# Optimization experiments

Hardware: AMD Instinct MI355X
Metric: run time of the kernel (lower is better)

The kernel has to match this reference:

```python
import jax, jax.numpy as jnp
from jax import lax

D_MODEL = 1024
BATCH = 8
SEQ = 2048
DEPTH = 1
DEC_BATCH = 16
DEC_SEQ = 16
PAST_LEN = 2048

CHUNK = 64
EPS = 1e-6
LRU_WIDTH = 512
LRU_BLOCKS = 8
LRU_BLOCK_DIM = LRU_WIDTH // LRU_BLOCKS
CONV_W = 4
LRU_C = 8.0
N_HEADS = 8
N_KV_HEADS = 2
HEAD_DIM = 64
GQ = N_HEADS // N_KV_HEADS
ATTN_WIDTH = N_HEADS * HEAD_DIM
KV_WIDTH = N_KV_HEADS * HEAD_DIM
WINDOW = 128
WINDOW_CHUNKS = WINDOW // CHUNK
MIX_WIDTH = LRU_WIDTH + ATTN_WIDTH
IN_WIDTH = 2 * LRU_WIDTH + ATTN_WIDTH + 2 * KV_WIDTH
PEER_HEADS = 8
N_KEYS = 128
N_EXPERTS = N_KEYS * N_KEYS
PEER_TOPK = 16
D_QUERY = 256
D_HALF = D_QUERY // 2
PEER_BLOCK = 128


def rmsnorm(x, g):
    xf = x.astype(jnp.float32)
    xf = xf * lax.rsqrt(jnp.mean(xf * xf, axis=-1, keepdims=True) + EPS)
    return xf.astype(x.dtype) * g


def project_inputs(xn, w_in, q_g, k_g):
    B, T, _ = xn.shape
    z = xn @ w_in
    o1 = LRU_WIDTH
    o2 = o1 + LRU_WIDTH
    o3 = o2 + ATTN_WIDTH
    o4 = o3 + KV_WIDTH
    u = z[..., :o1]
    gate = z[..., o1:o2]
    q = rmsnorm(z[..., o2:o3].reshape(B, T, N_HEADS, HEAD_DIM), q_g)
    k = rmsnorm(z[..., o3:o4].reshape(B, T, N_KV_HEADS, HEAD_DIM), k_g)
    v = z[..., o4:].reshape(B, T, N_KV_HEADS, HEAD_DIM)
    return u, gate, q, k, v


def causal_conv(u, buf, w, b):
    T = u.shape[1]
    full = jnp.concatenate([buf, u], axis=1)
    out = b + sum(full[:, j:j + T] * w[j] for j in range(CONV_W))
    return out, full[:, -(CONV_W - 1):]


def rg_lru(xc, h0, wa, ba, wi, bi, lam):
    B, T, _ = xc.shape
    xb = xc.reshape(B, T, LRU_BLOCKS, LRU_BLOCK_DIM)
    r = jax.nn.sigmoid(jnp.einsum('btnd,nde->btne', xb, wa).reshape(B, T, LRU_WIDTH) + ba)
    ig = jax.nn.sigmoid(jnp.einsum('btnd,nde->btne', xb, wi).reshape(B, T, LRU_WIDTH) + bi)
    log_a = -LRU_C * r.astype(jnp.float32) * jax.nn.softplus(-lam.astype(jnp.float32))
    a = jnp.exp(log_a)
    drive = jnp.sqrt(-jnp.expm1(2.0 * log_a)) * (ig * xc).astype(jnp.float32)

    def combine(lhs, rhs):
        return (lhs[0] * rhs[0], rhs[0] * lhs[1] + rhs[1])

    a_cum, h = lax.associative_scan(combine, (a, drive), axis=1)
    h = h + a_cum * h0.astype(jnp.float32)[:, None, :]
    return h.astype(xc.dtype), h[:, -1].astype(h0.dtype)


def recurrent_group(u, gate, conv_buf, h0, conv_w, conv_b, wa, ba, wi, bi, lam):
    xc, new_buf = causal_conv(u, conv_buf, conv_w, conv_b)
    h, h_last = rg_lru(xc, h0, wa, ba, wi, bi, lam)
    return h * jax.nn.gelu(gate), new_buf, h_last


def sink_softmax(s, sink_b):
    m = jnp.maximum(jnp.max(s, axis=-1, keepdims=True), sink_b)
    p = jnp.exp(s - m)
    return p / (jnp.sum(p, axis=-1, keepdims=True) + jnp.exp(sink_b - m))


def attention_prompt(q, k, v, sinks):
    B, S = q.shape[:2]
    NC = S // CHUNK
    KB = (WINDOW_CHUNKS + 1) * CHUNK
    qc = q.reshape(B, NC, CHUNK, N_KV_HEADS, GQ, HEAD_DIM)

    def band(t):
        tc = t.reshape(B, NC, CHUNK, N_KV_HEADS, HEAD_DIM)
        tp = jnp.concatenate([jnp.zeros_like(tc[:, :WINDOW_CHUNKS]), tc], axis=1)
        return jnp.concatenate([tp[:, j:j + NC] for j in range(WINDOW_CHUNKS + 1)], axis=2)

    kb, vb = band(k), band(v)
    key_chunk = jnp.arange(NC)[:, None] - WINDOW_CHUNKS + jnp.arange(KB)[None, :] // CHUNK
    valid = (key_chunk >= 0)[None, :, None, None, None, :]
    s = jnp.einsum('bncgrd,bnkgd->bngrck', qc, kb).astype(jnp.float32) * (HEAD_DIM ** -0.5)
    s = jnp.where(valid, s, -jnp.inf)
    sink_b = sinks.astype(jnp.float32).reshape(N_KV_HEADS, GQ)[None, None, :, :, None, None]
    p = sink_softmax(s, sink_b).astype(v.dtype)
    o = jnp.einsum('bngrck,bnkgd->bncgrd', p, vb).reshape(B, S, ATTN_WIDTH)
    return o, k[:, -WINDOW:], v[:, -WINDOW:]


def attention_sample(q, k, v, cache_k, cache_v, sinks):
    B, T = q.shape[:2]
    kf = jnp.concatenate([cache_k, k], axis=1)
    vf = jnp.concatenate([cache_v, v], axis=1)
    qg = q.reshape(B, T, N_KV_HEADS, GQ, HEAD_DIM)
    s = jnp.einsum('btgrd,bkgd->bgrtk', qg, kf).astype(jnp.float32) * (HEAD_DIM ** -0.5)
    sink_b = sinks.astype(jnp.float32).reshape(N_KV_HEADS, GQ)[None, :, :, None, None]
    p = sink_softmax(s, sink_b).astype(v.dtype)
    o = jnp.einsum('bgrtk,bkgd->btgrd', p, vf).reshape(B, T, ATTN_WIDTH)
    return o, kf[:, -WINDOW:], vf[:, -WINDOW:]


def merge_groups(x, lru_out, attn_out, g_lru, g_attn, w_out):
    cat = jnp.concatenate([rmsnorm(lru_out, g_lru), rmsnorm(attn_out, g_attn)], axis=-1)
    return x + cat @ w_out


def peer(xn, w_query, sub_keys1, sub_keys2, expert_u, expert_v):
    T = xn.shape[0]
    q = (xn @ w_query).reshape(T, PEER_HEADS, 2, D_HALF)
    s1 = jnp.einsum('thd,kd->thk', q[:, :, 0], sub_keys1).astype(jnp.float32)
    s2 = jnp.einsum('thd,kd->thk', q[:, :, 1], sub_keys2).astype(jnp.float32)
    v1, i1 = lax.top_k(s1, PEER_TOPK)
    v2, i2 = lax.top_k(s2, PEER_TOPK)
    cand_s = (v1[..., :, None] + v2[..., None, :]).reshape(T, PEER_HEADS, PEER_TOPK * PEER_TOPK)
    cand_i = (i1[..., :, None] * N_KEYS + i2[..., None, :]).reshape(T, PEER_HEADS, PEER_TOPK * PEER_TOPK)
    top_s, top_pos = lax.top_k(cand_s, PEER_TOPK)
    idx = jnp.take_along_axis(cand_i, top_pos, axis=-1)
    gates = jax.nn.softmax(top_s, axis=-1)
    u = expert_u[idx]
    act = jax.nn.gelu(jnp.einsum('thkd,td->thk', u, xn).astype(jnp.float32))
    return jnp.einsum('thk,thkd->td', (gates * act).astype(xn.dtype), expert_v[idx])


def setup_inputs(seed: int = 0) -> dict:
    key = jax.random.key(seed)
    ks = jax.random.split(key, 32)
    f = jnp.float32
    nrm = lambda k, shape, sc: jax.random.normal(k, shape, f) * sc
    cache_win = min(WINDOW, PAST_LEN)
    a8 = jax.random.uniform(ks[12], (DEPTH, LRU_WIDTH), f, minval=0.9, maxval=0.999)
    a_base = a8 ** (1.0 / LRU_C)
    lam = jnp.log(a_base) - jnp.log1p(-a_base)
    return {
        "x_prompt": nrm(ks[0], (BATCH, SEQ, D_MODEL), 1.0),
        "x_sample": nrm(ks[1], (DEC_BATCH, DEC_SEQ, D_MODEL), 1.0),
        "cache_attn_k": nrm(ks[2], (DEPTH, DEC_BATCH, cache_win, N_KV_HEADS, HEAD_DIM), 1.0),
        "cache_attn_v": nrm(ks[3], (DEPTH, DEC_BATCH, cache_win, N_KV_HEADS, HEAD_DIM), 1.0),
        "state_conv": nrm(ks[4], (DEPTH, DEC_BATCH, CONV_W - 1, LRU_WIDTH), 1.0),
        "state_lru": nrm(ks[5], (DEPTH, DEC_BATCH, LRU_WIDTH), 0.5),
        "ln1_g": 1.0 + nrm(ks[6], (DEPTH, D_MODEL), 0.02),
        "w_in": nrm(ks[7], (DEPTH, D_MODEL, IN_WIDTH), D_MODEL ** -0.5),
        "conv_w": nrm(ks[8], (DEPTH, CONV_W, LRU_WIDTH), CONV_W ** -0.5),
        "conv_b": nrm(ks[9], (DEPTH, LRU_WIDTH), 0.01),
        "lru_wa": nrm(ks[10], (DEPTH, LRU_BLOCKS, LRU_BLOCK_DIM, LRU_BLOCK_DIM), LRU_BLOCK_DIM ** -0.5),
        "lru_ba": nrm(ks[11], (DEPTH, LRU_WIDTH), 0.01),
        "lru_wi": nrm(ks[13], (DEPTH, LRU_BLOCKS, LRU_BLOCK_DIM, LRU_BLOCK_DIM), LRU_BLOCK_DIM ** -0.5),
        "lru_bi": nrm(ks[14], (DEPTH, LRU_WIDTH), 0.01),
        "lru_lambda": lam,
        "q_norm_g": 1.0 + nrm(ks[15], (DEPTH, HEAD_DIM), 0.02),
        "k_norm_g": 1.0 + nrm(ks[16], (DEPTH, HEAD_DIM), 0.02),
        "attn_sinks": nrm(ks[17], (DEPTH, N_HEADS), 0.5),
        "g_lru_out": 1.0 + nrm(ks[18], (DEPTH, LRU_WIDTH), 0.02),
        "g_attn_out": 1.0 + nrm(ks[19], (DEPTH, ATTN_WIDTH), 0.02),
        "w_out": nrm(ks[20], (DEPTH, MIX_WIDTH, D_MODEL), MIX_WIDTH ** -0.5),
        "ln2_g": 1.0 + nrm(ks[21], (DEPTH, D_MODEL), 0.02),
        "peer_w_query": nrm(ks[22], (DEPTH, D_MODEL, PEER_HEADS * D_QUERY), D_MODEL ** -0.5),
        "peer_sub_keys1": nrm(ks[23], (DEPTH, N_KEYS, D_HALF), D_HALF ** -0.5),
        "peer_sub_keys2": nrm(ks[24], (DEPTH, N_KEYS, D_HALF), D_HALF ** -0.5),
        "peer_u": nrm(ks[25], (DEPTH, N_EXPERTS, D_MODEL), D_MODEL ** -0.5),
        "peer_v": nrm(ks[26], (DEPTH, N_EXPERTS, D_MODEL), 0.1),
    }


def reference(x_prompt, x_sample, cache_attn_k, cache_attn_v, state_conv, state_lru,
              ln1_g, w_in, conv_w, conv_b, lru_wa, lru_ba, lru_wi, lru_bi, lru_lambda,
              q_norm_g, k_norm_g, attn_sinks, g_lru_out, g_attn_out, w_out, ln2_g,
              peer_w_query, peer_sub_keys1, peer_sub_keys2, peer_u, peer_v):
    y_p, y_s = x_prompt, x_sample
    Bp, Sp = y_p.shape[:2]
    Bs, Ts = y_s.shape[:2]
    nk_p, nv_p, nc_p, nh_p = [], [], [], []
    nk_s, nv_s, nc_s, nh_s = [], [], [], []
    for l in range(DEPTH):
        lru_args = (conv_w[l], conv_b[l], lru_wa[l], lru_ba[l], lru_wi[l], lru_bi[l], lru_lambda[l])
        peer_args = (peer_w_query[l], peer_sub_keys1[l], peer_sub_keys2[l], peer_u[l], peer_v[l])

        u, gate, q, k, v = project_inputs(rmsnorm(y_p, ln1_g[l]), w_in[l], q_norm_g[l], k_norm_g[l])
        zero_buf = jnp.zeros((Bp, CONV_W - 1, LRU_WIDTH), y_p.dtype)
        zero_h = jnp.zeros((Bp, LRU_WIDTH), y_p.dtype)
        lru_out, cbuf, h_last = recurrent_group(u, gate, zero_buf, zero_h, *lru_args)
        attn_out, kbuf, vbuf = attention_prompt(q, k, v, attn_sinks[l])
        y_p = merge_groups(y_p, lru_out, attn_out, g_lru_out[l], g_attn_out[l], w_out[l])
        xn2 = rmsnorm(y_p, ln2_g[l]).reshape(-1, PEER_BLOCK, D_MODEL)
        ffn = lax.map(lambda blk: peer(blk, *peer_args), xn2)
        y_p = y_p + ffn.reshape(Bp, Sp, D_MODEL)
        nk_p.append(kbuf); nv_p.append(vbuf); nc_p.append(cbuf); nh_p.append(h_last)

        u, gate, q, k, v = project_inputs(rmsnorm(y_s, ln1_g[l]), w_in[l], q_norm_g[l], k_norm_g[l])
        lru_out, cbuf, h_last = recurrent_group(u, gate, state_conv[l], state_lru[l], *lru_args)
        attn_out, kbuf, vbuf = attention_sample(q, k, v, cache_attn_k[l], cache_attn_v[l], attn_sinks[l])
        y_s = merge_groups(y_s, lru_out, attn_out, g_lru_out[l], g_attn_out[l], w_out[l])
        xn2 = rmsnorm(y_s, ln2_g[l]).reshape(Bs * Ts, D_MODEL)
        y_s = y_s + peer(xn2, *peer_args).reshape(Bs, Ts, D_MODEL)
        nk_s.append(kbuf); nv_s.append(vbuf); nc_s.append(cbuf); nh_s.append(h_last)

    return (y_p, y_s,
            jnp.stack(nk_p), jnp.stack(nv_p), jnp.stack(nc_p), jnp.stack(nh_p),
            jnp.stack(nk_s), jnp.stack(nv_s), jnp.stack(nc_s), jnp.stack(nh_s))
```

## Files before the change

### kernel.hip

```cpp
#include <hip/hip_runtime.h>
#include <hip/hip_cooperative_groups.h>
#include <cstdio>
namespace cg = cooperative_groups;

#define DI __device__ __forceinline__
typedef __bf16 bf2_t __attribute__((ext_vector_type(2)));
typedef float fl2_t __attribute__((ext_vector_type(2)));
typedef short bf16x8 __attribute__((ext_vector_type(8)));
typedef float f32x16 __attribute__((ext_vector_type(16)));
typedef unsigned short u16;
typedef unsigned u32x4 __attribute__((ext_vector_type(4)));
#define MFMA32(a, b, c) __builtin_amdgcn_mfma_f32_32x32x16_bf16((a), (b), (c), 0, 0, 0)

constexpr int TP = 16384, TS = 256, TT = 16640;
constexpr float EPS = 1e-6f;
constexpr float USCALE = 512.0f, VSCALE = 64.0f;

constexpr size_t O_Y = 0;
constexpr size_t O_KP = 17039360, O_VP = 17170432, O_CONVP = 17301504, O_LRUP = 17313792;
constexpr size_t O_KS = 17317888, O_VS = 17580032, O_CONVS = 17842176, O_LRUS = 17866752;

constexpr size_t al(size_t x) { return (x + 255) & ~size_t(255); }
constexpr size_t W_WTIN = 0;
constexpr size_t W_WTOUT = W_WTIN + al(1792ull * 1024 * 2);
constexpr size_t W_WTQ = W_WTOUT + al(1024ull * 1024 * 2);
constexpr size_t W_K1B = W_WTQ + al(2048ull * 1024 * 2);
constexpr size_t W_K2B = W_K1B + al(128 * 128 * 2);
constexpr size_t W_WAT = W_K2B + al(128 * 128 * 2);
constexpr size_t W_WIT = W_WAT + al(8 * 64 * 64 * 2);
constexpr size_t W_C8 = W_WIT + al(8 * 64 * 64 * 2);
constexpr size_t W_UB = W_C8 + al(512 * 4);
constexpr size_t W_VB = W_UB + al(16384ull * 1024 * 2);
constexpr size_t W_RB = W_VB + al(16384ull * 1024 * 2);
constexpr size_t W_XB = W_RB;
constexpr size_t W_CAT = W_RB;
constexpr size_t W_SIDX = W_RB;
constexpr size_t W_SGATE = W_RB + al(TT * 128ull * 4);
constexpr size_t W_RC = W_RB + al(TT * 1024ull * 2);
constexpr size_t W_U = W_RC;
constexpr size_t W_GG = W_RC + TT * 512ull * 2;
constexpr size_t W_HB = W_RC;
constexpr size_t W_Q = W_RC + al(TT * 1024ull * 2);
constexpr size_t W_KP = W_Q + al(TT * 512ull * 2);
constexpr size_t W_KS = W_KP + al(TP * 128ull * 2);
constexpr size_t W_VTP = W_KS + al(16 * 192 * 128 * 2);
constexpr size_t W_VTS = W_VTP + al(8 * 128 * 2048ull * 2);
constexpr size_t W_SUMA = W_VTS + al(16 * 128 * 192 * 2);
constexpr size_t W_SUMH = W_SUMA + al(512 * 512 * 4);
constexpr size_t W_RS1 = W_SUMH + al(512 * 512 * 4);
constexpr size_t W_SSQL = W_RS1 + al(TT * 4);
constexpr size_t W_SSQA = W_SSQL + al(TT * 4 * 4);
constexpr size_t W_SSQ2 = W_SSQA + al(TT * 8 * 4);
constexpr size_t W_PQ = W_SSQ2 + al(TT * 16 * 4);
constexpr size_t W_TOPL = W_PQ;
constexpr size_t W_PART = W_PQ;
constexpr size_t W_WTS = W_SGATE + al(TT * 128ull * 4);
constexpr size_t W_RS2 = W_PQ + al(TT * 2048ull * 2);
constexpr size_t W_BAR = W_RS2 + al(TT * 4);
constexpr size_t W_END = W_BAR + al(3456 * 4);

struct Params {
  const float *x_p, *x_s, *cache_k, *cache_v, *state_conv, *state_lru, *ln1_g, *w_in, *conv_w, *conv_b,
      *lru_wa, *lru_ba, *lru_wi, *lru_bi, *lru_lambda, *q_g, *k_g, *sinks, *g_lru, *g_attn, *w_out, *ln2_g,
      *w_query, *sk1, *sk2, *peer_u, *peer_v;
  float* out;
  char* ws;
};

DI unsigned pk2(float a, float b) {
  fl2_t f = {a, b};
  return __builtin_bit_cast(unsigned, __builtin_convertvector(f, bf2_t));
}
DI float bf_lo(unsigned u) { return __uint_as_float(u << 16); }
DI float bf_hi(unsigned u) { return __uint_as_float(u & 0xffff0000u); }
DI float bf1(u16 v) { return __uint_as_float(((unsigned)v) << 16); }
DI float sigmoidf_(float x) { return 1.0f / (1.0f + __expf(-x)); }
DI float gelu_(float x) {
  float z = 0.7978845608028654f * (x + 0.044715f * x * x * x);
  return x / (1.0f + __expf(-2.0f * z));
}
DI int crow(int r, int h) { return (r & 3) + 8 * (r >> 2) + 4 * h; }

DI void transpose_tile(const float* __restrict__ src, int ld_src, u16* __restrict__ dst, int ld_dst, int k0, int n0,
                       const float* __restrict__ gain, float* tile) {
  const int tid = threadIdx.x;
  const int c = tid & 63, r0 = tid >> 6;
  __syncthreads();
#pragma unroll 4
  for (int rr = 0; rr < 16; ++rr) {
    int r = rr * 4 + r0;
    float v = src[(size_t)(k0 + r) * ld_src + n0 + c];
    if (gain) v *= gain[k0 + r];
    tile[r * 65 + c] = v;
  }
  __syncthreads();
  const int n = tid >> 2, kq = (tid & 3) * 16;
  unsigned pk[8];
#pragma unroll
  for (int i = 0; i < 8; ++i) pk[i] = pk2(tile[(kq + 2 * i) * 65 + n], tile[(kq + 2 * i + 1) * 65 + n]);
  uint4* d = (uint4*)(dst + (size_t)(n0 + n) * ld_dst + k0 + kq);
  d[0] = make_uint4(pk[0], pk[1], pk[2], pk[3]);
  d[1] = make_uint4(pk[4], pk[5], pk[6], pk[7]);
}

DI void wf_tile(const Params& p, int hh, int ktile) {
  const int tid = threadIdx.x, lane = tid & 63, w = tid >> 6, wn = w & 1, wm = w >> 1, tl = lane & 31, h = lane >> 5;
  const float* sk = (hh & 1) ? p.sk2 : p.sk1;
  f32x16 acc[2][2];
#pragma unroll
  for (int i = 0; i < 2; ++i)
#pragma unroll
    for (int j = 0; j < 2; ++j)
#pragma unroll
      for (int r = 0; r < 16; ++r) acc[i][j][r] = 0.f;
  const int kcol0 = ktile * 128 + wm * 64 + tl;
  const float g2a = p.ln2_g[kcol0], g2b = p.ln2_g[kcol0 + 32];
#pragma unroll 2
  for (int kk = 0; kk < 8; ++kk) {
    bf16x8 a[2], b[2];
#pragma unroll
    for (int i = 0; i < 2; ++i) {
      const float4* sp = (const float4*)(sk + (size_t)(wn * 64 + i * 32 + tl) * 128 + kk * 16 + h * 8);
      const float4 x = sp[0], y = sp[1];
      u32x4 t; t[0] = pk2(x.x, x.y); t[1] = pk2(x.z, x.w); t[2] = pk2(y.x, y.y); t[3] = pk2(y.z, y.w);
      a[i] = __builtin_bit_cast(bf16x8, t);
    }
#pragma unroll
    for (int j = 0; j < 2; ++j) {
      const float gg = j ? g2b : g2a;
      const float4* sp = (const float4*)(p.w_query + (size_t)(kcol0 + j * 32) * 2048 + hh * 128 + kk * 16 + h * 8);
      const float4 x = sp[0], y = sp[1];
      u32x4 t; t[0] = pk2(x.x * gg, x.y * gg); t[1] = pk2(x.z * gg, x.w * gg); t[2] = pk2(y.x * gg, y.y * gg); t[3] = pk2(y.z * gg, y.w * gg);
      b[j] = __builtin_bit_cast(bf16x8, t);
    }
#pragma unroll
    for (int i = 0; i < 2; ++i)
#pragma unroll
      for (int j = 0; j < 2; ++j) acc[i][j] = MFMA32(a[i], b[j], acc[i][j]);
  }
  u16* dst = (u16*)(p.ws + W_WTQ);
#pragma unroll
  for (int i = 0; i < 2; ++i)
#pragma unroll
    for (int j = 0; j < 2; ++j)
#pragma unroll
      for (int r = 0; r < 16; r += 2) {
        const int key = wn * 64 + i * 32 + crow(r, h);
        const unsigned pkv = pk2(acc[i][j][r], acc[i][j][r + 1]);
        dst[(size_t)(hh * 128 + key) * 1024 + kcol0 + j * 32] = (u16)(pkv & 0xffffu);
        dst[(size_t)(hh * 128 + key + 1) * 1024 + kcol0 + j * 32] = (u16)(pkv >> 16);
      }
}

DI void phase0(const Params& p, char* smem) {
  const int nb = gridDim.x, bid = blockIdx.x, tid = threadIdx.x;
  char* ws = p.ws;
  float* tile = (float*)smem;
  for (int it = bid; it < 848; it += nb) {
    if (it < 448) {
      int kt = it / 28, nt = it % 28;
      transpose_tile(p.w_in, 1792, (u16*)(ws + W_WTIN), 1024, kt * 64, nt * 64, p.ln1_g, tile);
    } else if (it < 704) {
      int j = it - 448;
      int kt = j >> 4, nt = j & 15;
      const float* gain = (kt < 8) ? p.g_lru : (p.g_attn - 512);
      transpose_tile(p.w_out, 1024, (u16*)(ws + W_WTOUT), 1024, kt * 64, nt * 64, gain, tile);
    } else if (it < 832) {
      wf_tile(p, (it - 704) >> 3, (it - 704) & 7);
    } else {
      int j = it - 832;
      int n = j & 7;
      if (j < 8) transpose_tile(p.lru_wa + n * 4096, 64, (u16*)(ws + W_WAT) + n * 4096, 64, 0, 0, nullptr, tile);
      else transpose_tile(p.lru_wi + n * 4096, 64, (u16*)(ws + W_WIT) + n * 4096, 64, 0, 0, nullptr, tile);
    }
  }
  const size_t gt = (size_t)bid * 256 + tid, gstride = (size_t)nb * 256;
  {
    for (size_t i = gt; i < 16384ull * 64; i += gstride) {
      const int e = (int)(i >> 6), c16 = (int)(i & 63);
      const float4* su = (const float4*)(p.peer_u + (size_t)e * 1024 + c16 * 16);
      const float4* sv = (const float4*)(p.peer_v + (size_t)e * 1024 + c16 * 16);
      const float4* g2 = (const float4*)(p.ln2_g + c16 * 16);
      u32x4 ou, ov;
#pragma unroll
      for (int q = 0; q < 4; ++q) {
        const float4 a = su[q], g = g2[q], c = sv[q];
        int pu = 0, pv = 0;
        pu = __builtin_amdgcn_cvt_pk_fp8_f32(a.x * g.x * USCALE, a.y * g.y * USCALE, pu, false);
        pu = __builtin_amdgcn_cvt_pk_fp8_f32(a.z * g.z * USCALE, a.w * g.w * USCALE, pu, true);
        pv = __builtin_amdgcn_cvt_pk_fp8_f32(c.x * VSCALE, c.y * VSCALE, pv, false);
        pv = __builtin_amdgcn_cvt_pk_fp8_f32(c.z * VSCALE, c.w * VSCALE, pv, true);
        ou[q] = (unsigned)pu; ov[q] = (unsigned)pv;
      }
      const size_t off = ((size_t)((c16 >> 3) * 16384 + e)) * 128 + (c16 & 7) * 16;
      *(u32x4*)(ws + W_UB + off) = ou;
      *(u32x4*)(ws + W_VB + off) = ov;
    }
  }
  for (size_t i = gt; i < 4096; i += gstride) {
    const float* s = (i < 2048) ? p.sk1 : p.sk2;
    size_t j = (i & 2047);
    const float4* sp = (const float4*)s + j * 2;
    float4 a = sp[0], b = sp[1];
    uint4 o = make_uint4(pk2(a.x, a.y), pk2(a.z, a.w), pk2(b.x, b.y), pk2(b.z, b.w));
    ((uint4*)(ws + ((i < 2048) ? W_K1B : W_K2B)))[j] = o;
  }
  for (size_t i = gt; i < 512; i += gstride) {
    float l = p.lru_lambda[i];
    float sp = (l < -15.f) ? -l : log1pf(expf(-l));
    ((float*)(ws + W_C8))[i] = -8.0f * sp;
  }
  for (size_t i = gt; i < 16 * 128 * 16; i += gstride) {
    int b = (int)(i >> 11), rem = (int)(i & 2047);
    int t = rem >> 4, c8i = rem & 15;
    const float4* sk = (const float4*)(p.cache_k + ((size_t)(b * 128 + t) * 128 + c8i * 8));
    float4 a = sk[0], bb = sk[1];
    uint4 o = make_uint4(pk2(a.x, a.y), pk2(a.z, a.w), pk2(bb.x, bb.y), pk2(bb.z, bb.w));
    *(uint4*)(ws + W_KS + ((size_t)(b * 192 + t) * 128 + c8i * 8) * 2) = o;
    const float4* sv = (const float4*)(p.cache_v + ((size_t)(b * 128 + t) * 128 + c8i * 8));
    float4 va = sv[0], vb = sv[1];
    if (t >= 16) {
      float4* dk = (float4*)(p.out + O_KS + ((size_t)(b * 128 + t - 16) * 128 + c8i * 8));
      dk[0] = a; dk[1] = bb;
      float4* dv = (float4*)(p.out + O_VS + ((size_t)(b * 128 + t - 16) * 128 + c8i * 8));
      dv[0] = va; dv[1] = vb;
    }
    u16* vt = (u16*)(ws + W_VTS) + (size_t)b * 128 * 192;
    float vv[8] = {va.x, va.y, va.z, va.w, vb.x, vb.y, vb.z, vb.w};
#pragma unroll
    for (int q = 0; q < 8; ++q) vt[(size_t)(c8i * 8 + q) * 192 + t] = (u16)(pk2(vv[q], 0.f) & 0xffffu);
  }
  for (size_t i = gt; i < 16 * 48 * 128; i += gstride) {
    int b = (int)(i / (48 * 128)), rem = (int)(i % (48 * 128));
    ((u16*)(ws + W_KS))[(size_t)(b * 192 + 144) * 128 + rem] = 0;
    int ch = rem / 48, tt = rem % 48;
    ((u16*)(ws + W_VTS))[(size_t)(b * 128 + ch) * 192 + 144 + tt] = 0;
  }
  {
    const int lane = tid & 63;
    const int gw = bid * 4 + (tid >> 6), nw = nb * 4;
    for (int m = gw; m < TT; m += nw) {
      const float* xr = (m < TP) ? (p.x_p + (size_t)m * 1024) : (p.x_s + (size_t)(m - TP) * 1024);
      const float4* xp = (const float4*)xr;
      float ss = 0.f;
      uint4* dst = (uint4*)(ws + W_XB + (size_t)m * 2048);
#pragma unroll
      for (int q = 0; q < 2; ++q) {
        float4 a = xp[q * 128 + lane * 2], b = xp[q * 128 + lane * 2 + 1];
        ss += a.x * a.x + a.y * a.y + a.z * a.z + a.w * a.w + b.x * b.x + b.y * b.y + b.z * b.z + b.w * b.w;
        dst[q * 64 + lane] = make_uint4(pk2(a.x, a.y), pk2(a.z, a.w), pk2(b.x, b.y), pk2(b.z, b.w));
      }
#pragma unroll
      for (int s = 32; s >= 1; s >>= 1) ss += __shfl_xor(ss, s);
      if (lane == 0) ((float*)(ws + W_RS1))[m] = rsqrtf(ss * (1.0f / 1024.0f) + EPS);
    }
  }
}

DI unsigned f2ord(float f) { unsigned u = __float_as_uint(f); return u ^ ((unsigned)((int)u >> 31) | 0x80000000u); }
DI float ord2f(unsigned u) { return __uint_as_float((u & 0x80000000u) ? (u ^ 0x80000000u) : ~u); }
DI void cas_desc(unsigned& a, unsigned& b) { unsigned mx = a > b ? a : b, mn = a > b ? b : a; a = mx; b = mn; }
DI void sort16_desc(unsigned (&v)[16]) {
#pragma unroll
  for (int k = 2; k <= 16; k <<= 1)
#pragma unroll
    for (int j = k >> 1; j > 0; j >>= 1)
#pragma unroll
      for (int i = 0; i < 16; ++i) {
        int l = i ^ j;
        if (l > i) {
          if ((i & k) == 0) cas_desc(v[i], v[l]); else cas_desc(v[l], v[i]);
        }
      }
}
DI void merge16_desc(unsigned (&v)[16]) {
#pragma unroll
  for (int j = 8; j > 0; j >>= 1)
#pragma unroll
    for (int i = 0; i < 16; ++i) {
      int l = i ^ j;
      if (l > i) cas_desc(v[i], v[l]);
    }
}
DI void merge_top16(unsigned (&a)[16], unsigned (&b)[16]) {
#pragma unroll
  for (int i = 0; i < 16; ++i) a[i] = a[i] > b[15 - i] ? a[i] : b[15 - i];
  merge16_desc(a);
}


template <int MODE>
DI void gemm_tile(const Params& p, int mt, int nt, char* smem) {
  constexpr int LROW = 144;
  char* ws = p.ws;
  const char* Wt = ws + (MODE == 1 ? W_WTIN : (MODE == 2 ? W_WTOUT : W_WTQ));
  const char* X = ws + (MODE == 1 ? W_XB : (MODE == 2 ? W_CAT : W_HB));
  char* sW = smem;
  char* sX = smem + 128 * LROW;
  const int tid = threadIdx.x, lane = tid & 63, w = tid >> 6, wn = w & 1, wm = w >> 1;
  const int tl = lane & 31, h = lane >> 5;
  const char* gW = Wt + (size_t)(nt * 128) * 2048;
  const char* gX = X + (size_t)(mt * 128) * 2048;
  u32x4 rW[4], rX[4];
  f32x16 acc[2][2];
#pragma unroll
  for (int i = 0; i < 2; ++i)
#pragma unroll
    for (int j = 0; j < 2; ++j)
#pragma unroll
      for (int r = 0; r < 16; ++r) acc[i][j][r] = 0.f;

  const int m_lane[2] = {mt * 128 + wm * 64 + tl, mt * 128 + wm * 64 + 32 + tl};
  float ratio[2] = {1.f, 1.f}, fscale[2] = {1.f, 1.f};
  if (MODE == 2) {
#pragma unroll
    for (int j = 0; j < 2; ++j) {
      const float4 sl = *(const float4*)(ws + W_SSQL + (size_t)m_lane[j] * 16);
      const float4 sa0 = *(const float4*)(ws + W_SSQA + (size_t)m_lane[j] * 32);
      const float4 sa1 = *(const float4*)(ws + W_SSQA + (size_t)m_lane[j] * 32 + 16);
      float rsl = rsqrtf((sl.x + sl.y + sl.z + sl.w) * (1.0f / 512.0f) + EPS);
      float rsa = rsqrtf((sa0.x + sa0.y + sa0.z + sa0.w + sa1.x + sa1.y + sa1.z + sa1.w) * (1.0f / 512.0f) + EPS);
      ratio[j] = rsl / rsa;
      fscale[j] = rsa;
    }
  } else if (MODE == 1) {
#pragma unroll
    for (int j = 0; j < 2; ++j) fscale[j] = ((const float*)(ws + W_RS1))[m_lane[j]];
  } else {
#pragma unroll
    for (int j = 0; j < 2; ++j) {
      const float4* sp = (const float4*)(ws + W_SSQ2 + (size_t)m_lane[j] * 64);
      float4 a = sp[0], b = sp[1], c = sp[2], d = sp[3];
      float s = a.x + a.y + a.z + a.w + b.x + b.y + b.z + b.w + c.x + c.y + c.z + c.w + d.x + d.y + d.z + d.w;
      fscale[j] = rsqrtf(s * (1.0f / 1024.0f) + EPS);
    }
  }

#pragma unroll
  for (int i = 0; i < 4; ++i) {
    int c = tid + 256 * i, row = c >> 3, kc = c & 7;
    rW[i] = *(const u32x4*)(gW + (size_t)row * 2048 + kc * 16);
    rX[i] = *(const u32x4*)(gX + (size_t)row * 2048 + kc * 16);
  }
  for (int ks = 0; ks < 16; ++ks) {
    __syncthreads();
#pragma unroll
    for (int i = 0; i < 4; ++i) {
      int c = tid + 256 * i, row = c >> 3, kc = c & 7;
      *(u32x4*)(sW + row * LROW + kc * 16) = rW[i];
      *(u32x4*)(sX + row * LROW + kc * 16) = rX[i];
    }
// ... 448 lines not shown
        for (int kt = 0; kt < 2; ++kt)
#pragma unroll
          for (int r = 0; r < 16; ++r) {
            int key = kc * 64 + kt * 32 + crow(r, h);
            if (key >= nkeys) S[kt][r] = -INFINITY;
          }
      }
      {
        float mx = -INFINITY;
#pragma unroll
        for (int kt = 0; kt < 2; ++kt)
#pragma unroll
          for (int r = 0; r < 16; ++r) mx = fmaxf(mx, S[kt][r]);
        mx = fmaxf(mx, __shfl_xor(mx, 32));
        const float mnew = fmaxf(mrun, mx);
        const float alpha = __expf(mrun - mnew);
        float ps = 0.f;
#pragma unroll
        for (int kt = 0; kt < 2; ++kt)
#pragma unroll
          for (int r = 0; r < 16; ++r) {
            float pv = __expf(S[kt][r] - mnew);
            S[kt][r] = pv;
            ps += pv;
          }
        ps += __shfl_xor(ps, 32);
        lrun = lrun * alpha + ps;
        mrun = mnew;
#pragma unroll
        for (int dt = 0; dt < 2; ++dt)
#pragma unroll
          for (int r = 0; r < 16; ++r) O[dt][r] *= alpha;
      }
#pragma unroll
      for (int kt = 0; kt < 2; ++kt)
#pragma unroll
        for (int s2 = 0; s2 < 2; ++s2) {
          u32x4 pp;
          pp[0] = pk2(S[kt][8 * s2 + 0], S[kt][8 * s2 + 1]);
          pp[1] = pk2(S[kt][8 * s2 + 2], S[kt][8 * s2 + 3]);
          pp[2] = pk2(S[kt][8 * s2 + 4], S[kt][8 * s2 + 5]);
          pp[3] = pk2(S[kt][8 * s2 + 6], S[kt][8 * s2 + 7]);
          const bf16x8 bp = __builtin_bit_cast(bf16x8, pp);
#pragma unroll
          for (int dt = 0; dt < 2; ++dt) {
            const int d = dt * 32 + tl;
            const uint2 lo = *(const uint2*)(sV + d * 400 + (kc * 64 + kt * 32 + 16 * s2 + 4 * h) * 2);
            const uint2 hi = *(const uint2*)(sV + d * 400 + (kc * 64 + kt * 32 + 16 * s2 + 8 + 4 * h) * 2);
            u32x4 av4;
            av4[0] = lo.x; av4[1] = lo.y; av4[2] = hi.x; av4[3] = hi.y;
            O[dt] = MFMA32(__builtin_bit_cast(bf16x8, av4), bp, O[dt]);
          }
        }
    }
    const float inv = 1.0f / lrun;
    float ss = 0.f;
    u16* dst = (u16*)(ws + W_CAT) + (size_t)mqj * 1024 + 512 + hq * 64;
#pragma unroll
    for (int dt = 0; dt < 2; ++dt)
#pragma unroll
      for (int g4 = 0; g4 < 4; ++g4) {
        int d = dt * 32 + 8 * g4 + 4 * h;
        float v0 = O[dt][4 * g4] * inv, v1 = O[dt][4 * g4 + 1] * inv, v2 = O[dt][4 * g4 + 2] * inv, v3 = O[dt][4 * g4 + 3] * inv;
        ss += v0 * v0 + v1 * v1 + v2 * v2 + v3 * v3;
        if (qvalid) *(uint2*)(dst + d) = make_uint2(pk2(v0, v1), pk2(v2, v3));
      }
    ss += __shfl_xor(ss, 32);
    if (qvalid && h == 0) ((float*)(ws + W_SSQA))[(size_t)mqj * 8 + hq] = ss;
    }
  }
}

struct CandTab { int i[64]; int j[64]; int n; };
constexpr CandTab make_tab() {
  CandTab t{};
  int n = 0;
  for (int i = 0; i < 16; ++i)
    for (int j = 0; j < 16; ++j)
      if ((i + 1) * (j + 1) <= 16) { t.i[n] = i; t.j[n] = j; ++n; }
  t.n = n;
  return t;
}

DI void route2(const Params& p, char* smem) {
  char* ws = p.ws;
  constexpr CandTab CT = make_tab();
  const int tid = threadIdx.x;
  unsigned* Lp = (unsigned*)smem + tid * 33;
  for (int base = blockIdx.x * 256; base < TT * 8; base += gridDim.x * 256) {
    const int it = base + tid;
    const int mm = it >> 3, hd = it & 7;
    unsigned l1[16], l2[16];
    {
      const u32x4* s1 = (const u32x4*)((const unsigned*)(ws + W_TOPL) + ((size_t)mm * 16 + hd * 2) * 16);
#pragma unroll
      for (int q = 0; q < 4; ++q) {
        const u32x4 a = s1[q], b = s1[4 + q];
        l1[4 * q] = a[0]; l1[4 * q + 1] = a[1]; l1[4 * q + 2] = a[2]; l1[4 * q + 3] = a[3];
        l2[4 * q] = b[0]; l2[4 * q + 1] = b[1]; l2[4 * q + 2] = b[2]; l2[4 * q + 3] = b[3];
      }
    }
#pragma unroll
    for (int i = 0; i < 16; ++i) { Lp[i] = l1[i]; Lp[16 + i] = l2[i]; }
    float f1[16], f2[16];
#pragma unroll
    for (int i = 0; i < 16; ++i) { f1[i] = ord2f(l1[i] & ~127u); f2[i] = ord2f(l2[i] & ~127u); }
    unsigned top[16], tmp[16];
#pragma unroll
    for (int grp = 0; grp < 4; ++grp) {
#pragma unroll
      for (int q = 0; q < 16; ++q) {
        const int cidx = grp * 16 + q;
        unsigned key = 0;
        if (cidx < CT.n) {
          const int ci = CT.i[cidx], cj = CT.j[cidx];
          key = (f2ord(f1[ci] + f2[cj]) & ~255u) | (unsigned)(255 - (ci * 16 + cj));
        }
        if (grp == 0) top[q] = key; else tmp[q] = key;
      }
      if (grp == 0) sort16_desc(top);
      else { sort16_desc(tmp); merge_top16(top, tmp); }
    }
    float sv[16]; int ex[16];
    float smax = -INFINITY;
#pragma unroll
    for (int q = 0; q < 16; ++q) {
      const int code = 255 - (int)(top[q] & 255u);
      const int ci = code >> 4, cj = code & 15;
      const unsigned a = Lp[ci], bb = Lp[16 + cj];
      const int i1 = 127 - (int)(a & 127u), i2 = 127 - (int)(bb & 127u);
      sv[q] = ord2f(a & ~127u) + ord2f(bb & ~127u);
      ex[q] = i1 * 128 + i2;
      smax = fmaxf(smax, sv[q]);
    }
    float sum = 0.f;
#pragma unroll
    for (int q = 0; q < 16; ++q) { sv[q] = __expf(sv[q] - smax); sum += sv[q]; }
    const float inv = 1.0f / sum;
    int4* di = (int4*)((int*)(ws + W_SIDX) + (size_t)mm * 128 + hd * 16);
    float4* dg = (float4*)((float*)(ws + W_SGATE) + (size_t)mm * 128 + hd * 16);
#pragma unroll
    for (int q = 0; q < 4; ++q) {
      di[q] = make_int4(ex[4 * q], ex[4 * q + 1], ex[4 * q + 2], ex[4 * q + 3]);
      dg[q] = make_float4(sv[4 * q] * inv, sv[4 * q + 1] * inv, sv[4 * q + 2] * inv, sv[4 * q + 3] * inv);
    }
  }
}

DI void peer_u_phase(const Params& p) {
  char* ws = p.ws;
  const int lane = threadIdx.x & 63, w = threadIdx.x >> 6, g = lane >> 3, li = lane & 7;
  const int v = blockIdx.x & 7, bx = blockIdx.x >> 3, nbx = (gridDim.x - v + 7) >> 3;
  const int gwx = bx * 4 + w, nwx = nbx * 4;
  const char* Us = ws + W_UB + (size_t)v * 16384 * 128 + li * 16;
  const int* sidx = (const int*)(ws + W_SIDX) + g * 16;
  int4 ix[4];
  u32x4 hq0, hq1;
  int m = gwx;
  if (m < TT) {
#pragma unroll
    for (int q = 0; q < 4; ++q) ix[q] = ((const int4*)(sidx + (size_t)m * 128))[q];
    const u32x4* hp = (const u32x4*)(ws + W_HB + (size_t)m * 2048 + v * 256 + li * 32);
    hq0 = hp[0]; hq1 = hp[1];
  }
  for (; m < TT; m += nwx) {
    const int idx[16] = {ix[0].x, ix[0].y, ix[0].z, ix[0].w, ix[1].x, ix[1].y, ix[1].z, ix[1].w,
                         ix[2].x, ix[2].y, ix[2].z, ix[2].w, ix[3].x, ix[3].y, ix[3].z, ix[3].w};
    u32x4 rows[16];
#pragma unroll
    for (int s2 = 0; s2 < 16; ++s2) rows[s2] = *(const u32x4*)(Us + (size_t)idx[s2] * 128);
    fl2_t hv[8];
    hv[0] = {bf_lo(hq0[0]), bf_hi(hq0[0])}; hv[1] = {bf_lo(hq0[1]), bf_hi(hq0[1])};
    hv[2] = {bf_lo(hq0[2]), bf_hi(hq0[2])}; hv[3] = {bf_lo(hq0[3]), bf_hi(hq0[3])};
    hv[4] = {bf_lo(hq1[0]), bf_hi(hq1[0])}; hv[5] = {bf_lo(hq1[1]), bf_hi(hq1[1])};
    hv[6] = {bf_lo(hq1[2]), bf_hi(hq1[2])}; hv[7] = {bf_lo(hq1[3]), bf_hi(hq1[3])};
    const int mn = m + nwx;
    if (mn < TT) {
#pragma unroll
      for (int q = 0; q < 4; ++q) ix[q] = ((const int4*)(sidx + (size_t)mn * 128))[q];
      const u32x4* hp = (const u32x4*)(ws + W_HB + (size_t)mn * 2048 + v * 256 + li * 32);
      hq0 = hp[0]; hq1 = hp[1];
    }
    float ps[16];
#pragma unroll
    for (int s2 = 0; s2 < 16; ++s2) {
      fl2_t acc = {0.f, 0.f};
#pragma unroll
      for (int d = 0; d < 4; ++d) {
        const fl2_t lo = __builtin_amdgcn_cvt_pk_f32_fp8((int)rows[s2][d], false);
        const fl2_t hi = __builtin_amdgcn_cvt_pk_f32_fp8((int)rows[s2][d], true);
        acc = __builtin_elementwise_fma(lo, hv[2 * d], acc);
        acc = __builtin_elementwise_fma(hi, hv[2 * d + 1], acc);
      }
      ps[s2] = acc.x + acc.y;
    }
#pragma unroll
    for (int st = 0; st < 3; ++st) {
      const int bit = 4 >> st, half = 8 >> st;
      const bool upper = (li & bit) != 0;
#pragma unroll
      for (int i = 0; i < half; ++i) {
        const float send = upper ? ps[i] : ps[i + half];
        const float keep = upper ? ps[i + half] : ps[i];
        ps[i] = keep + __shfl_xor(send, bit);
      }
    }
    const int sl = ((li >> 2) & 1) * 8 + ((li >> 1) & 1) * 4 + (li & 1) * 2;
    *(float2*)((float*)(ws + W_PART) + ((size_t)m * 8 + v) * 128 + g * 16 + sl) = make_float2(ps[0], ps[1]);
  }
}

DI void peer_combine(const Params& p) {
  char* ws = p.ws;
  const size_t gt = (size_t)blockIdx.x * 256 + threadIdx.x, gstride = (size_t)gridDim.x * 256;
  for (size_t i = gt; i < (size_t)TT * 128; i += gstride) {
    const size_t m = i >> 7, sl = i & 127;
    const float* pp = (const float*)(ws + W_PART) + m * 1024 + sl;
    float d = 0.f;
#pragma unroll
    for (int v = 0; v < 8; ++v) d += pp[v * 128];
    const float rs2 = ((const float*)(ws + W_RS2))[m];
    const float gate = ((const float*)(ws + W_SGATE))[i];
    ((float*)(ws + W_WTS))[i] = gelu_(d * rs2 * (1.0f / USCALE)) * gate * (1.0f / VSCALE);
  }
}

DI void peer_v_phase(const Params& p) {
  char* ws = p.ws;
  const int lane = threadIdx.x & 63, w = threadIdx.x >> 6, g = lane >> 3, li = lane & 7;
  const int v = blockIdx.x & 7, bx = blockIdx.x >> 3, nbx = (gridDim.x - v + 7) >> 3;
  const int gwx = bx * 4 + w, nwx = nbx * 4;
  const char* Vs = ws + W_VB + (size_t)v * 16384 * 128 + li * 16;
  const int* sidx = (const int*)(ws + W_SIDX) + g * 16;
  const float* wts = (const float*)(ws + W_WTS) + g * 16;
  int4 ix[4];
  float4 wx[4];
  int m = gwx;
  if (m < TT) {
#pragma unroll
    for (int q = 0; q < 4; ++q) { ix[q] = ((const int4*)(sidx + (size_t)m * 128))[q]; wx[q] = ((const float4*)(wts + (size_t)m * 128))[q]; }
  }
  for (; m < TT; m += nwx) {
    const int idx[16] = {ix[0].x, ix[0].y, ix[0].z, ix[0].w, ix[1].x, ix[1].y, ix[1].z, ix[1].w,
                         ix[2].x, ix[2].y, ix[2].z, ix[2].w, ix[3].x, ix[3].y, ix[3].z, ix[3].w};
    const float wt[16] = {wx[0].x, wx[0].y, wx[0].z, wx[0].w, wx[1].x, wx[1].y, wx[1].z, wx[1].w,
                          wx[2].x, wx[2].y, wx[2].z, wx[2].w, wx[3].x, wx[3].y, wx[3].z, wx[3].w};
    u32x4 rows[16];
#pragma unroll
    for (int s2 = 0; s2 < 16; ++s2) rows[s2] = *(const u32x4*)(Vs + (size_t)idx[s2] * 128);
    const int mn = m + nwx;
    if (mn < TT) {
#pragma unroll
      for (int q = 0; q < 4; ++q) { ix[q] = ((const int4*)(sidx + (size_t)mn * 128))[q]; wx[q] = ((const float4*)(wts + (size_t)mn * 128))[q]; }
    }
    fl2_t acc[8];
#pragma unroll
    for (int q = 0; q < 8; ++q) acc[q] = {0.f, 0.f};
#pragma unroll
    for (int s2 = 0; s2 < 16; ++s2) {
      const fl2_t ww = {wt[s2], wt[s2]};
#pragma unroll
      for (int d = 0; d < 4; ++d) {
        const fl2_t lo = __builtin_amdgcn_cvt_pk_f32_fp8((int)rows[s2][d], false);
        const fl2_t hi = __builtin_amdgcn_cvt_pk_f32_fp8((int)rows[s2][d], true);
        acc[2 * d] = __builtin_elementwise_fma(lo, ww, acc[2 * d]);
        acc[2 * d + 1] = __builtin_elementwise_fma(hi, ww, acc[2 * d + 1]);
      }
    }
    float ps[16];
#pragma unroll
    for (int q = 0; q < 8; ++q) { ps[2 * q] = acc[q].x; ps[2 * q + 1] = acc[q].y; }
#pragma unroll
    for (int st = 0; st < 3; ++st) {
      const int bit = 32 >> st, half = 8 >> st;
      const bool upper = (lane & bit) != 0;
#pragma unroll
      for (int i = 0; i < half; ++i) {
        const float send = upper ? ps[i] : ps[i + half];
        const float keep = upper ? ps[i + half] : ps[i];
        ps[i] = keep + __shfl_xor(send, bit);
      }
    }
    const int cl = ((g >> 2) & 1) * 8 + ((g >> 1) & 1) * 4 + (g & 1) * 2;
    float2* yp = (float2*)(p.out + O_Y + (size_t)m * 1024 + v * 128 + li * 16 + cl);
    float2 yv = *yp;
    yv.x += ps[0]; yv.y += ps[1];
    *yp = yv;
  }
}

#define XB_TMO      128
#define XB_XCNT(j)  (256  + 64 * (j))
#define XB_XSUB(j)  (1280 + 64 * (j))
#define XB_XGEN(j)  (2304 + 64 * (j))
#define XB_TOP      3328
#define XB_TOPGEN   3392
#define XCD_BAR_WORDS 3456
#define XB_SPIN_CAP (1u << 18)
#define LAS __attribute__((address_space(3)))
DI unsigned xb_ld(unsigned* p) { return __hip_atomic_load(p, __ATOMIC_RELAXED, __HIP_MEMORY_SCOPE_AGENT); }
DI unsigned xb_add(unsigned* p, unsigned v) { return __hip_atomic_fetch_add(p, v, __ATOMIC_RELAXED, __HIP_MEMORY_SCOPE_AGENT); }
DI unsigned xb_xcc_id() { return (unsigned)__builtin_amdgcn_s_getreg((3 << 11) | 20) & 0xFu; }
#define XB_SPIN(cond, bar) do { unsigned _sp = 0; while (cond) { __builtin_amdgcn_s_sleep(1); \
    if ((++_sp & 255u) == 0u) { if (xb_ld(&(bar)[XB_TMO])) break; if (_sp > XB_SPIN_CAP) { atomicAdd(&(bar)[XB_TMO], 1u); break; } } } } while (0)
struct XcdBarrier { unsigned* bar; unsigned x; volatile LAS unsigned* st; };
DI XcdBarrier xcd_barrier_post(unsigned* bar, volatile LAS unsigned* st) {
  XcdBarrier b; b.bar = bar; b.x = xb_xcc_id(); b.st = st;
  if (threadIdx.x == 0) (void)xb_add(&bar[XB_XCNT(b.x)], 1u);
  return b;
}
DI void xcd_barrier_complete(unsigned* bar, unsigned x, unsigned& nloc, unsigned& nx) {
  const unsigned G = gridDim.x * gridDim.y * gridDim.z;
  unsigned sum, cnt, mine, sp = 0u;
  for (;;) {
    sum = 0u; cnt = 0u; mine = 0u;
#pragma unroll
    for (unsigned j = 0; j < 16; ++j) { const unsigned c = xb_ld(&bar[XB_XCNT(j)]); sum += c; cnt += (c > 0u) ? 1u : 0u; mine = (j == x) ? c : mine; }
    if (sum == G) break;
    __builtin_amdgcn_s_sleep(1);
    if ((++sp & 255u) == 0u) { if (xb_ld(&bar[XB_TMO])) break; if (sp > XB_SPIN_CAP) { atomicAdd(&bar[XB_TMO], 1u); break; } }
  }
  nloc = mine > 0u ? mine : 1u; nx = cnt > 0u ? cnt : 1u;
}
DI void xcd_barrier(const XcdBarrier& b) {
  asm volatile("s_waitcnt vmcnt(0)" ::: "memory");
  __syncthreads();
  if (threadIdx.x == 0) {
    unsigned* bar = b.bar;
    __builtin_amdgcn_s_waitcnt(0);
    unsigned nloc = b.st[0], nx = b.st[1];
    if (nloc == 0u) { xcd_barrier_complete(bar, b.x, nloc, nx); b.st[0] = nloc; b.st[1] = nx; }
    const unsigned old = xb_add(&bar[XB_XSUB(b.x)], 1u);
    const unsigned gen = old / nloc;
    if (old + 1u == (gen + 1u) * nloc) {
      __builtin_amdgcn_fence(__ATOMIC_RELEASE, "agent");
      asm volatile("s_waitcnt vmcnt(0)" ::: "memory");
      const unsigned og = xb_add(&bar[XB_TOP], 1u);
      const unsigned tg = og / nx;
      if (og + 1u == (tg + 1u) * nx) xb_add(&bar[XB_TOPGEN], 1u);
      else XB_SPIN(xb_ld(&bar[XB_TOPGEN]) == tg, bar);
      __builtin_amdgcn_fence(__ATOMIC_ACQUIRE, "agent");
      xb_add(&bar[XB_XGEN(b.x)], 1u);
      asm volatile("s_waitcnt vmcnt(0)" ::: "memory");
    } else {
      XB_SPIN(xb_ld(&bar[XB_XGEN(b.x)]) == gen, bar);
      __builtin_amdgcn_fence(__ATOMIC_ACQUIRE, "agent");
      asm volatile("s_waitcnt vmcnt(0)" ::: "memory");
    }
  }
  __syncthreads();
}

__global__ void __launch_bounds__(256, 2) hymba_mega(Params p) {
  __shared__ __attribute__((aligned(16))) char smem[53248];
  __shared__ uint4 xb_words;
  cg::grid_group grid = cg::this_grid();
  const int nb = gridDim.x, bid = blockIdx.x;
  if (threadIdx.x == 0) xb_words = make_uint4(0u, 0u, 0u, 0u);
  __syncthreads();
  XcdBarrier xb = xcd_barrier_post((unsigned*)(p.ws + W_BAR), (volatile LAS unsigned*)&xb_words);
  if (p.out == nullptr) grid.sync();
  phase0(p, smem);
  xcd_barrier(xb);
  for (int t = bid; t < 130 * 14; t += nb) gemm_tile<1>(p, t / 14, t % 14, smem);
  xcd_barrier(xb);
  for (int it = bid; it < 512; it += nb) lru_item<0>(p, it, smem);
  xcd_barrier(xb);
  for (int it = bid; it < 528 + 544; it += nb) {
    if (it < 528) lru_item<1>(p, it, smem);
    else attn_item(p, it - 528, smem);
  }
  xcd_barrier(xb);
  for (int t = bid; t < 130 * 8; t += nb) gemm_tile<2>(p, t >> 3, t & 7, smem);
  xcd_barrier(xb);
  for (int t = bid; t < 130 * 16; t += nb) gemm_tile<3>(p, t >> 4, t & 15, smem);
  xcd_barrier(xb);
  __syncthreads();
  route2(p, smem);
  xcd_barrier(xb);
  peer_u_phase(p);
  xcd_barrier(xb);
  peer_combine(p);
  xcd_barrier(xb);
  peer_v_phase(p);
}

extern "C" void kernel_launch(void* const* d_in, const int* in_sizes, int n_in, void* d_out, int out_size, void* d_ws,
                              size_t ws_size, hipStream_t stream) {
  static int grid_blocks = 0;
  if (!grid_blocks) {
    int dev = 0, cus = 0, per_cu = 0;
    (void)hipGetDevice(&dev);
    (void)hipDeviceGetAttribute(&cus, hipDeviceAttributeMultiprocessorCount, dev);
    (void)hipOccupancyMaxActiveBlocksPerMultiprocessor(&per_cu, hymba_mega, 256, 0);
    if (per_cu > 2) per_cu = 2;
    if (per_cu < 1) per_cu = 1;
    grid_blocks = cus * per_cu;
  }
  if (ws_size < W_END) fprintf(stderr, "workspace too small: %zu < %zu\n", ws_size, (size_t)W_END);
  Params p{};
  const float** pp = (const float**)&p;
  for (int i = 0; i < 27; ++i) pp[i] = (const float*)d_in[i];
  p.out = (float*)d_out;
  p.ws = (char*)d_ws;
  (void)hipMemsetAsync((char*)d_ws + W_BAR, 0, XCD_BAR_WORDS * 4, stream);
  void* args[] = {&p};
  hipError_t e = hipLaunchCooperativeKernel((void*)hymba_mega, dim3(grid_blocks), dim3(256), args, 0, stream);
  if (e != hipSuccess) fprintf(stderr, "cooperative launch failed: %s (grid %d)\n", hipGetErrorString(e), grid_blocks);
}
```

Baseline: 937.5 us.

## Move PEER fp8 table conversion into idle slots of GEMM phases

The fp8 conversion of the PEER U and V tables is taken out of phase0 and split into two passes. The U table is converted by blocks that have no tile in the last round of gemm phase 2, and the V table likewise during gemm phase 3. This fills the tail-imbalance idle time with the table work instead of serialising it up front. The gather loops in the PEER U and V phases also switch to 32-bit unsigned offset arithmetic for the row addresses, which should simplify address computation. If the leftover blocks are few, the conversion could stretch those phases.

New measurement: 905.4 us. 1.04x faster.

```diff
diff --git a/kernel.hip b/kernel.hip
--- a/kernel.hip
+++ b/kernel.hip
@@ -152,6 +152,30 @@
       }
 }
 
+DI void conv_table(const Params& p, bool isU, int part, int nparts) {
+  char* ws = p.ws;
+  const float* src = isU ? p.peer_u : p.peer_v;
+  char* dstb = ws + (isU ? W_UB : W_VB);
+  const float scale = isU ? USCALE : VSCALE;
+  for (size_t i = (size_t)part * 256 + threadIdx.x; i < 16384ull * 64; i += (size_t)nparts * 256) {
+    const int e = (int)(i >> 6), c16 = (int)(i & 63);
+    const float4* su = (const float4*)(src + (size_t)e * 1024 + c16 * 16);
+    const float4* g2 = (const float4*)(p.ln2_g + c16 * 16);
+    u32x4 ou;
+#pragma unroll
+    for (int q = 0; q < 4; ++q) {
+      float4 a = su[q];
+      if (isU) { const float4 g = g2[q]; a.x *= g.x; a.y *= g.y; a.z *= g.z; a.w *= g.w; }
+      int pu = 0;
+      pu = __builtin_amdgcn_cvt_pk_fp8_f32(a.x * scale, a.y * scale, pu, false);
+      pu = __builtin_amdgcn_cvt_pk_fp8_f32(a.z * scale, a.w * scale, pu, true);
+      ou[q] = (unsigned)pu;
+    }
+    const size_t off = ((size_t)((c16 >> 3) * 16384 + e)) * 128 + (c16 & 7) * 16;
+    *(u32x4*)(dstb + off) = ou;
+  }
+}
+
 DI void phase0(const Params& p, char* smem) {
   const int nb = gridDim.x, bid = blockIdx.x, tid = threadIdx.x;
   char* ws = p.ws;
@@ -175,28 +199,6 @@
     }
   }
   const size_t gt = (size_t)bid * 256 + tid, gstride = (size_t)nb * 256;
-  {
-    for (size_t i = gt; i < 16384ull * 64; i += gstride) {
-      const int e = (int)(i >> 6), c16 = (int)(i & 63);
-      const float4* su = (const float4*)(p.peer_u + (size_t)e * 1024 + c16 * 16);
-      const float4* sv = (const float4*)(p.peer_v + (size_t)e * 1024 + c16 * 16);
-      const float4* g2 = (const float4*)(p.ln2_g + c16 * 16);
-      u32x4 ou, ov;
-#pragma unroll
-      for (int q = 0; q < 4; ++q) {
-        const float4 a = su[q], g = g2[q], c = sv[q];
-        int pu = 0, pv = 0;
-        pu = __builtin_amdgcn_cvt_pk_fp8_f32(a.x * g.x * USCALE, a.y * g.y * USCALE, pu, false);
-        pu = __builtin_amdgcn_cvt_pk_fp8_f32(a.z * g.z * USCALE, a.w * g.w * USCALE, pu, true);
-        pv = __builtin_amdgcn_cvt_pk_fp8_f32(c.x * VSCALE, c.y * VSCALE, pv, false);
-        pv = __builtin_amdgcn_cvt_pk_fp8_f32(c.z * VSCALE, c.w * VSCALE, pv, true);
-        ou[q] = (unsigned)pu; ov[q] = (unsigned)pv;
-      }
-      const size_t off = ((size_t)((c16 >> 3) * 16384 + e)) * 128 + (c16 & 7) * 16;
-      *(u32x4*)(ws + W_UB + off) = ou;
-      *(u32x4*)(ws + W_VB + off) = ov;
-    }
-  }
   for (size_t i = gt; i < 4096; i += gstride) {
     const float* s = (i < 2048) ? p.sk1 : p.sk2;
     size_t j = (i & 2047);
@@ -951,7 +953,8 @@
   const int lane = threadIdx.x & 63, w = threadIdx.x >> 6, g = lane >> 3, li = lane & 7;
   const int v = blockIdx.x & 7, bx = blockIdx.x >> 3, nbx = (gridDim.x - v + 7) >> 3;
   const int gwx = bx * 4 + w, nwx = nbx * 4;
-  const char* Us = ws + W_UB + (size_t)v * 16384 * 128 + li * 16;
+  const char* Us = ws + W_UB + (size_t)v * 16384 * 128;
+  const unsigned loff = li * 16;
   const int* sidx = (const int*)(ws + W_SIDX) + g * 16;
   int4 ix[4];
   u32x4 hq0, hq1;
@@ -967,7 +970,7 @@
                          ix[2].x, ix[2].y, ix[2].z, ix[2].w, ix[3].x, ix[3].y, ix[3].z, ix[3].w};
     u32x4 rows[16];
 #pragma unroll
-    for (int s2 = 0; s2 < 16; ++s2) rows[s2] = *(const u32x4*)(Us + (size_t)idx[s2] * 128);
+    for (int s2 = 0; s2 < 16; ++s2) rows[s2] = *(const u32x4*)(Us + (((unsigned)idx[s2] << 7) + loff));
     fl2_t hv[8];
     hv[0] = {bf_lo(hq0[0]), bf_hi(hq0[0])}; hv[1] = {bf_lo(hq0[1]), bf_hi(hq0[1])};
     hv[2] = {bf_lo(hq0[2]), bf_hi(hq0[2])}; hv[3] = {bf_lo(hq0[3]), bf_hi(hq0[3])};
@@ -1029,7 +1032,8 @@
   const int lane = threadIdx.x & 63, w = threadIdx.x >> 6, g = lane >> 3, li = lane & 7;
   const int v = blockIdx.x & 7, bx = blockIdx.x >> 3, nbx = (gridDim.x - v + 7) >> 3;
   const int gwx = bx * 4 + w, nwx = nbx * 4;
-  const char* Vs = ws + W_VB + (size_t)v * 16384 * 128 + li * 16;
+  const char* Vs = ws + W_VB + (size_t)v * 16384 * 128;
+  const unsigned loff = li * 16;
   const int* sidx = (const int*)(ws + W_SIDX) + g * 16;
   const float* wts = (const float*)(ws + W_WTS) + g * 16;
   int4 ix[4];
@@ -1046,7 +1050,7 @@
                           wx[2].x, wx[2].y, wx[2].z, wx[2].w, wx[3].x, wx[3].y, wx[3].z, wx[3].w};
     u32x4 rows[16];
 #pragma unroll
-    for (int s2 = 0; s2 < 16; ++s2) rows[s2] = *(const u32x4*)(Vs + (size_t)idx[s2] * 128);
+    for (int s2 = 0; s2 < 16; ++s2) rows[s2] = *(const u32x4*)(Vs + (((unsigned)idx[s2] << 7) + loff));
     const int mn = m + nwx;
     if (mn < TT) {
 #pragma unroll
@@ -1171,8 +1175,10 @@
   }
   xcd_barrier(xb);
   for (int t = bid; t < 130 * 8; t += nb) gemm_tile<2>(p, t >> 3, t & 7, smem);
+  { const int extra = (130 * 8) % nb; if (bid >= extra) conv_table(p, true, bid - extra, nb - extra); }
   xcd_barrier(xb);
   for (int t = bid; t < 130 * 16; t += nb) gemm_tile<3>(p, t >> 4, t & 15, smem);
+  { const int extra = (130 * 16) % nb; if (bid >= extra) conv_table(p, false, bid - extra, nb - extra); }
   xcd_barrier(xb);
   __syncthreads();
   route2(p, smem);
```
